# Performance work log

Hardware: AMD Instinct MI355X
Metric: run time of the kernel (lower is better)

## Reference

```python
"""Hybrid decoder layer: parallel RG-LRU branch and DSA-indexed sparse attention branch, merged by per-channel sigmoid gates (Griffin-style), followed by a causal ConvFFN; DeepNorm post-normalisation.

Inputs:  x (BATCH, SEQ, D_MODEL) float32, per-layer weights stacked on a leading DEPTH axis,
         one T5 relative-position bias table (REL_BUCKETS, N_HEADS) shared by all layers.
Output:  (BATCH, SEQ, D_MODEL).
"""
import math
import jax, jax.numpy as jnp
from jax import lax
import numpy as np

D_MODEL = 2048
BATCH = 8
SEQ = 2048
DEPTH = 1

D_RNN = D_MODEL
LRU_BLOCKS = 16
LRU_BLOCK = D_RNN // LRU_BLOCKS
LRU_CONV = 4
LRU_C = 8.0
N_HEADS = 16
HEAD_DIM = 128
IDX_HEADS = 16
IDX_DIM = 64
TOPK_MAX = 256
Q_BLOCK = 128
REL_BUCKETS = 32
REL_MAX_DIST = 128
D_FF = 3 * D_MODEL
FFN_CONV = 3
LN_EPS = 1e-5
ALPHA = (2.0 * DEPTH) ** 0.25
BETA = (8.0 * DEPTH) ** -0.25

SPLITS = (D_RNN, D_RNN, N_HEADS * HEAD_DIM, HEAD_DIM, HEAD_DIM,
          IDX_HEADS * IDX_DIM, IDX_DIM, IDX_HEADS, D_MODEL, D_MODEL)
D_IN = sum(SPLITS)
OFFSETS = tuple(int(v) for v in np.cumsum(SPLITS)[:-1])


def layer_norm(x, g, b):
    xf = x.astype(jnp.float32)
    mu = jnp.mean(xf, axis=-1, keepdims=True)
    var = jnp.mean(jnp.square(xf - mu), axis=-1, keepdims=True)
    y = (xf - mu) * lax.rsqrt(var + LN_EPS) * g.astype(jnp.float32) + b.astype(jnp.float32)
    return y.astype(x.dtype)


def causal_dwconv(x, w, b):
    width = w.shape[0]
    S = x.shape[1]
    xp = jnp.pad(x, ((0, 0), (width - 1, 0), (0, 0)))
    y = b + xp[:, 0:S] * w[0]
    for j in range(1, width):
        y = y + xp[:, j:j + S] * w[j]
    return y


def t5_bucket(rel):
    max_exact = REL_BUCKETS // 2
    nf = jnp.maximum(rel, 1).astype(jnp.float32)
    large = max_exact + (jnp.log(nf / max_exact) / math.log(REL_MAX_DIST / max_exact)
                         * (REL_BUCKETS - max_exact)).astype(jnp.int32)
    large = jnp.minimum(large, REL_BUCKETS - 1)
    return jnp.where(rel < max_exact, rel, large)


def rg_lru(x, gate_a_w, gate_a_b, gate_x_w, gate_x_b, lam):
    B, S, _ = x.shape
    xb = x.reshape(B, S, LRU_BLOCKS, LRU_BLOCK)
    r = jax.nn.sigmoid(jnp.einsum('bsnj,njk->bsnk', xb, gate_a_w).reshape(B, S, D_RNN) + gate_a_b)
    i = jax.nn.sigmoid(jnp.einsum('bsnj,njk->bsnk', xb, gate_x_w).reshape(B, S, D_RNN) + gate_x_b)
    log_a = -LRU_C * r.astype(jnp.float32) * jax.nn.softplus(-lam.astype(jnp.float32))
    a = jnp.exp(log_a)
    mult = jnp.sqrt(-jnp.expm1(2.0 * log_a))
    first = (jnp.arange(S) == 0)[None, :, None]
    mult = jnp.where(first, 1.0, mult)
    u = mult * (i * x).astype(jnp.float32)

    def combine(left, right):
        a1, b1 = left
        a2, b2 = right
        return a1 * a2, a2 * b1 + b2

    _, h = lax.associative_scan(combine, (a, u), axis=1)
    return h.astype(x.dtype)


def sparse_attention(q, k, v, qi, ki, wi, rel_bias, top_k):
    B, S, H, Dh = q.shape
    nb = S // Q_BLOCK
    qi32 = qi.astype(jnp.float32)
    ki32 = ki.astype(jnp.float32)
    wi32 = wi.astype(jnp.float32) * (IDX_HEADS ** -0.5)
    key_pos = jnp.arange(S)

    def to_blocks(t):
        return jnp.moveaxis(t.reshape((B, nb, Q_BLOCK) + t.shape[2:]), 1, 0)

    q_blocks = to_blocks(q)
    qi_blocks = to_blocks(qi32)
    wi_blocks = to_blocks(wi32)
    t_blocks = jnp.arange(S, dtype=jnp.int32).reshape(nb, Q_BLOCK)
    gather = jax.vmap(lambda tb, ib: tb[ib])

    def block_fn(args):
        q_b, qi_b, w_b, t_b = args
        dots = jnp.einsum('bthd,bsd->bths', qi_b, ki32) * (IDX_DIM ** -0.5)
        score = jnp.einsum('bths,bth->bts', jax.nn.relu(dots), w_b)
        causal = key_pos[None, :] <= t_b[:, None]
        score = jnp.where(causal[None], score, -jnp.inf)
        _, idx = lax.top_k(score, top_k)
        valid = idx <= t_b[None, :, None]
        k_sel = gather(k, idx)
        v_sel = gather(v, idx)
        logits = jnp.einsum('bthd,btkd->bhtk', q_b, k_sel).astype(jnp.float32) * (Dh ** -0.5)
        rel = t_b[None, :, None] - idx
        bias = rel_bias[t5_bucket(rel)].astype(jnp.float32)
        logits = logits + jnp.transpose(bias, (0, 3, 1, 2))
        logits = jnp.where(valid[:, None], logits, -jnp.inf)
        p = jax.nn.softmax(logits, axis=-1).astype(v.dtype)
        return jnp.einsum('bhtk,btkd->bthd', p, v_sel)

    out = lax.map(block_fn, (q_blocks, qi_blocks, wi_blocks, t_blocks))
    return jnp.moveaxis(out, 0, 1).reshape(B, S, H * Dh)


def setup_inputs(seed: int = 0) -> dict:
    key = jax.random.key(seed)
    ks = jax.random.split(key, 24)

    def nrm(k, shape, scale):
        return jax.random.normal(k, shape, jnp.float32) * scale

    u = jax.random.uniform(ks[9], (DEPTH, D_RNN), jnp.float32, minval=0.9 ** 2, maxval=0.999 ** 2)
    lru_lambda = -jnp.log(jnp.expm1(-0.5 * jnp.log(u)))
    return {
        "x": nrm(ks[0], (BATCH, SEQ, D_MODEL), 1.0),
        "w_in": nrm(ks[1], (DEPTH, D_MODEL, D_IN), D_MODEL ** -0.5),
        "lru_conv_w": nrm(ks[2], (DEPTH, LRU_CONV, D_RNN), LRU_CONV ** -0.5),
        "lru_conv_b": nrm(ks[3], (DEPTH, D_RNN), 0.01),
        "lru_gate_a_w": nrm(ks[4], (DEPTH, LRU_BLOCKS, LRU_BLOCK, LRU_BLOCK), LRU_BLOCK ** -0.5),
        "lru_gate_a_b": nrm(ks[5], (DEPTH, D_RNN), 0.01),
        "lru_gate_x_w": nrm(ks[6], (DEPTH, LRU_BLOCKS, LRU_BLOCK, LRU_BLOCK), LRU_BLOCK ** -0.5),
        "lru_gate_x_b": nrm(ks[7], (DEPTH, D_RNN), 0.01),
        "lru_lambda": lru_lambda,
        "idx_knorm_g": 1.0 + nrm(ks[10], (DEPTH, IDX_DIM), 0.01),
        "idx_knorm_b": nrm(ks[11], (DEPTH, IDX_DIM), 0.01),
        "rel_bias": nrm(ks[12], (REL_BUCKETS, N_HEADS), 0.1),
        "w_proj_lru": nrm(ks[13], (DEPTH, D_RNN, D_MODEL), D_RNN ** -0.5),
        "w_proj_attn": nrm(ks[14], (DEPTH, N_HEADS * HEAD_DIM, D_MODEL), (N_HEADS * HEAD_DIM) ** -0.5),
        "w_out": nrm(ks[15], (DEPTH, D_MODEL, D_MODEL), D_MODEL ** -0.5 * BETA),
        "ln1_g": 1.0 + nrm(ks[16], (DEPTH, D_MODEL), 0.01),
        "ln1_b": nrm(ks[17], (DEPTH, D_MODEL), 0.01),
        "ffn_w_up": nrm(ks[18], (DEPTH, D_MODEL, 2 * D_FF), D_MODEL ** -0.5),
        "ffn_conv_w": nrm(ks[19], (DEPTH, FFN_CONV, 2 * D_FF), FFN_CONV ** -0.5),
        "ffn_conv_b": nrm(ks[20], (DEPTH, 2 * D_FF), 0.01),
        "ffn_w_down": nrm(ks[21], (DEPTH, D_FF, D_MODEL), D_FF ** -0.5 * BETA),
        "ln2_g": 1.0 + nrm(ks[22], (DEPTH, D_MODEL), 0.01),
        "ln2_b": nrm(ks[23], (DEPTH, D_MODEL), 0.01),
    }


def reference(x, w_in, lru_conv_w, lru_conv_b, lru_gate_a_w, lru_gate_a_b, lru_gate_x_w, lru_gate_x_b,
              lru_lambda, idx_knorm_g, idx_knorm_b, rel_bias, w_proj_lru, w_proj_attn, w_out,
              ln1_g, ln1_b, ffn_w_up, ffn_conv_w, ffn_conv_b, ffn_w_down, ln2_g, ln2_b):
    B, S, _ = x.shape
    top_k = min(TOPK_MAX, S // 4)
    h = x
    for l in range(DEPTH):
        proj = h @ w_in[l]
        lru_x, lru_g, q, k, v, qi, ki, wi, g_lru, g_att = jnp.split(proj, OFFSETS, axis=-1)
        lru_x = causal_dwconv(lru_x, lru_conv_w[l], lru_conv_b[l])
        y_lru = jax.nn.gelu(lru_g, approximate=True) * rg_lru(
            lru_x, lru_gate_a_w[l], lru_gate_a_b[l], lru_gate_x_w[l], lru_gate_x_b[l], lru_lambda[l])
        q = q.reshape(B, S, N_HEADS, HEAD_DIM)
        qi = qi.reshape(B, S, IDX_HEADS, IDX_DIM)
        ki = layer_norm(ki, idx_knorm_g[l], idx_knorm_b[l])
        y_att = sparse_attention(q, k, v, qi, ki, wi, rel_bias, top_k)
        merged = (jax.nn.sigmoid(g_lru) * (y_lru @ w_proj_lru[l])
                  + jax.nn.sigmoid(g_att) * (y_att @ w_proj_attn[l]))
        h = layer_norm(ALPHA * h + merged @ w_out[l], ln1_g[l], ln1_b[l])
        up = causal_dwconv(h @ ffn_w_up[l], ffn_conv_w[l], ffn_conv_b[l])
        up_g, up_v = jnp.split(up, 2, axis=-1)
        ffn = (jax.nn.gelu(up_g, approximate=True) * up_v) @ ffn_w_down[l]
        h = layer_norm(ALPHA * h + ffn, ln2_g[l], ln2_b[l])
    return h
```

## Files before the change

### kernel.hip

```cpp
#include <hip/hip_runtime.h>
#include <hip/hip_cooperative_groups.h>
#include <cstdio>
#include <cstdint>
namespace cg = cooperative_groups;
namespace pg8 {
#define PG8_LAS __attribute__((address_space(3)))
typedef unsigned short bf16_t;
typedef short bf16x8 __attribute__((ext_vector_type(8)));
typedef float f32x4 __attribute__((ext_vector_type(4)));
typedef unsigned u32x4 __attribute__((ext_vector_type(4)));
constexpr int BM = 256, BK = 64, HALF = 128, HTB = HALF * BK * 2  , STAGE_BYTES = 8 * HTB, NXCD = 8, WGM = 8;

__host__ __device__ __forceinline__ int lds_byte(int r, int c) { const int st = (r >> 4) * 2 + (c >> 5), rr = r & 15, cc = c & 31, ob = rr * 64 + cc * 2; return st * 1024 + (ob ^ (((ob >> 9) & 1) << 5)); }
__host__ __device__ __forceinline__ void stage_rc(int b, int& R, int& C) { const int st = b / 1024, sb = b % 1024, swz = sb ^ (((sb >> 9) & 1) << 5); R = (st >> 1) * 16 + swz / 64; C = (st & 1) * 32 + (swz % 64) / 2; }
__host__ __device__ __forceinline__ int perm32(int rho) { const int n = rho >> 4, i = rho & 15; return 8 * (i >> 2) + 4 * n + (i & 3); }

struct Unit { int pm, pn; };
struct Gemm { const bf16_t* A; const bf16_t* Bt; int M, N, K, lda; size_t aalt; };

struct StaticOrder {
    int nM, nN, nwg, G, c;
    __host__ __device__ void init(int M, int N, int G_, int c_) { nM = M / BM; nN = N / BM; nwg = nM * nN; G = G_; c = c_; }
    __host__ __device__ bool next(int i, Unit& u) const {
        const long L = (long)i * G + c; if (L >= nwg) return false;
// ... 130 lines not shown
            asm volatile("" : "+v"(w0), "+v"(w1), "+v"(w2), "+v"(bb));
#pragma unroll
            for (int ai = 0; ai < 2; ++ai) {
#pragma unroll
                for (int m = 3; m >= 0; --m) {
                    const f32x4 cur = acc[ai][bj][m][n], prv = acc[ai][bj][m > 0 ? m - 1 : 0][n]; f32x4 o;
#pragma unroll
                    for (int k = 0; k < 4; ++k) { const float p1 = dpp_prev1(cur[k], prv[k]), p2 = dpp_prev2(cur[k], prv[k]); o[k] = bb[k] + w0[k] * p2 + w1[k] * p1 + w2[k] * cur[k]; }
                    asm volatile("" : "+v"(o));
                    acc[ai][bj][m][n] = o;
                }
            }
            if (bj == 1) {
#pragma unroll
                for (int ai = 0; ai < 2; ++ai)
#pragma unroll
                    for (int m = 0; m < 4; ++m) { const f32x4 g = acc[ai][0][m][n], v = acc[ai][1][m][n]; f32x4 o;
#pragma unroll
                        for (int k = 0; k < 4; ++k) { const float x = g[k]; const float e = __builtin_amdgcn_exp2f(-x * (2.3022082f + 0.10294324f * x * x)); o[k] = x * v[k] * __builtin_amdgcn_rcpf(1.0f + e); }
                        asm volatile("" : "+v"(o));
                        acc[ai][0][m][n] = o; }
            }
        }
        const int row0 = u.pm * BM + wr * 64 + fr;
#pragma unroll
        for (int ai = 0; ai < 2; ++ai)
#pragma unroll
            for (int m = 0; m < 4; ++m) { const f32x4 a = acc[ai][0][m][0], b = acc[ai][0][m][1];
                u32x4 w; w.x = cvt_pk_bf16(a[0], a[1]); w.y = cvt_pk_bf16(a[2], a[3]); w.z = cvt_pk_bf16(b[0], b[1]); w.w = cvt_pk_bf16(b[2], b[3]);
                *(u32x4*)(act + (size_t)(row0 + ai * HALF + m * 16) * ldact + chb) = w; }
    }
};
template <class Epi, class Sched, bool ALIGN_EPI = false, bool SP2 = false>
__device__ __forceinline__ void gemm_phase(PG8_LAS unsigned char* lds, const Gemm g, const Sched& S, const Epi& E) {
    int tid_l = threadIdx.x; asm volatile("" : "+v"(tid_l));
    const int tid = tid_l, wid = __builtin_amdgcn_readfirstlane(tid >> 6), lane = tid & 63, wr = wid >> 2, wc = wid & 3, fr = lane & 15, fq = lane >> 4;
    const int K = g.K, nt = K / BK;
    unsigned voffA[2], voffB[2];
#pragma unroll
    for (int i = 0; i < 2; ++i) { int R, C; stage_rc(tid * 16 + i * 8192, R, C); const int Rb = Epi::PERM ? ((R & ~31) + perm32(R & 31)) : R;
        voffA[i] = (unsigned)(R * g.lda + C) * 2u; voffB[i] = (unsigned)(Rb * K + C) * 2u; }
    const size_t kstep = (size_t)(BK * 2);
    const size_t hstep = (size_t)HALF * K * 2; const size_t hstepA = (size_t)HALF * g.lda * 2; const size_t tstepA = 2 * hstepA;
    const size_t tstep = 2 * hstep;
    const unsigned ldsw = (unsigned)wid * 1024u;
    const int aoff = lds_byte(wr * 64 + fr, fq * 8), boff = lds_byte(wc * 32 + fr, fq * 8);
#define PG8_SA(b, h) (((b) * 2 + (h)) * HTB)
#define PG8_SB(b, h) ((4 + (b) * 2 + (h)) * HTB)
#define PG8_STAGE(bufoff, gbase, voff) do { _Pragma("unroll") for (int _i = 0; _i < 2; ++_i) \
        __builtin_amdgcn_global_load_lds((const unsigned*)((const char*)(gbase) + (voff)[_i]), (PG8_LAS unsigned*)(lds + (bufoff) + ldsw + _i * 8192), 16, 0, 0); } while (0)
#define PG8_LDA(dst, b, h) do { _Pragma("unroll") for (int m = 0; m < 4; ++m) _Pragma("unroll") for (int k = 0; k < 2; ++k) dst[m][k] = *(const PG8_LAS bf16x8*)(lds + PG8_SA(b, h) + aoff + m * 2048 + k * 1024); } while (0)
#define PG8_LDB(dst, b, h) do { _Pragma("unroll") for (int n = 0; n < 2; ++n) _Pragma("unroll") for (int k = 0; k < 2; ++k) dst[n][k] = *(const PG8_LAS bf16x8*)(lds + PG8_SB(b, h) + boff + n * 2048 + k * 1024); } while (0)
#define PG8_MMA(ai, bj, At, Bt) do { __builtin_amdgcn_s_setprio(1); _Pragma("unroll") for (int m = 0; m < 4; ++m) _Pragma("unroll") for (int n = 0; n < 2; ++n) _Pragma("unroll") for (int k = 0; k < 2; ++k) \
        acc[ai][bj][m][n] = __builtin_amdgcn_mfma_f32_16x16x32_bf16(Bt[n][k], At[m][k], acc[ai][bj][m][n], 0, 0, 0); __builtin_amdgcn_s_setprio(0); } while (0)
#define PG8_WAIT_V(n) asm volatile("s_waitcnt vmcnt(" #n ")" ::: "memory")
#define PG8_WAIT_L(n) asm volatile("s_waitcnt lgkmcnt(" #n ")" ::: "memory")
#define PG8_BAR __builtin_amdgcn_s_barrier()
#define PG8_SCHED __builtin_amdgcn_sched_barrier(0)
    Unit cur, nxt; int ui = 0;
    if (!S.next(0, cur)) return;
    f32x4 acc[2][2][4][2];
#pragma unroll
    for (int a = 0; a < 2; ++a)
#pragma unroll
        for (int b = 0; b < 2; ++b)
#pragma unroll
            for (int m = 0; m < 4; ++m)
#pragma unroll
// ... 72 lines not shown
#undef PG8_SA
#undef PG8_SB
#undef PG8_STAGE
#undef PG8_LDA
#undef PG8_LDB
#undef PG8_MMA
#undef PG8_WAIT_V
#undef PG8_WAIT_L
#undef PG8_BAR
#undef PG8_SCHED
}
}
#define LAS __attribute__((address_space(3)))
typedef unsigned short bf16;
typedef unsigned v4u __attribute__((ext_vector_type(4)));
typedef unsigned v2u __attribute__((ext_vector_type(2)));
typedef float f32x4 __attribute__((ext_vector_type(4)));
typedef float f32x16 __attribute__((ext_vector_type(16)));
typedef short bf16x8 __attribute__((ext_vector_type(8)));
typedef short v4i16_t __attribute__((ext_vector_type(4)));
constexpr int NB = 8, S_ = 2048, D_ = 2048, T_ = NB * S_;
constexpr int NP = 11776;
constexpr int NIN = 11600;
constexpr int C_LX = 0, C_LG = 2048, C_Q = 4096, C_K = 6144, C_V = 6272, C_QI = 6400, C_KI = 7424, C_WI = 7488, C_GL = 7680, C_GA = 9728;
constexpr int FF = 6144, FF2 = 12288;
constexpr float LN_EPS = 1e-5f;
constexpr float ALPHA = 1.189207115f;
constexpr size_t MiB = 1u << 20;
constexpr size_t WS_WINT = 0, WS_XB = 48 * MiB;
constexpr size_t WS_WLA = 0, WS_WOUT = 16 * MiB, WS_WUP = 24 * MiB, WS_WDN = 72 * MiB;
constexpr size_t WS_PROJ = 112 * MiB;
constexpr size_t WS_KIN = 480 * MiB;
constexpr size_t WS_H1B = 112 * MiB, WS_ACT = 176 * MiB, WS_HEAD = 368 * MiB, WS_TAIL = 400 * MiB;
constexpr size_t WS_END = 482 * MiB;
constexpr int LDS_BYTES = 147456;

__device__ __forceinline__ float bf_lo(unsigned u) { return __uint_as_float(u << 16); }
__device__ __forceinline__ float bf_hi(unsigned u) { return __uint_as_float(u & 0xffff0000u); }
__device__ __forceinline__ float bf1(bf16 h) { return __uint_as_float(((unsigned)h) << 16); }
__device__ __forceinline__ unsigned f2bf(float f) { unsigned u = __float_as_uint(f); return (u + 0x7fffu + ((u >> 16) & 1u)) >> 16; }
__device__ __forceinline__ unsigned pk2(float lo, float hi) { return pg8::cvt_pk_bf16(lo, hi); }
__device__ __forceinline__ float sigmoidf_(float x) { return __builtin_amdgcn_rcpf(1.0f + __expf(-x)); }
__device__ __forceinline__ float gelu_t(float x) { const float e = __builtin_amdgcn_exp2f(-x * (2.3022082f + 0.10294324f * x * x)); return x * __builtin_amdgcn_rcpf(1.0f + e); }
__device__ __forceinline__ float wave_sum(float v) {
#pragma unroll
    for (int o = 1; o < 64; o <<= 1) v += __shfl_xor(v, o);
    return v;
}
struct P {
    const float *x, *w_in, *lru_conv_w, *lru_conv_b, *ga_w, *ga_b, *gx_w, *gx_b, *lam, *kn_g, *kn_b, *rel_bias, *w_pl, *w_pa, *w_out, *ln1_g, *ln1_b, *w_up, *fc_w, *fc_b, *w_dn, *ln2_g, *ln2_b;
    float* out; unsigned char* ws;
};
template <class MapN>
__device__ __forceinline__ void transpose_item(const float* W, int N, bf16* WT, int ldk, int koff, LAS float* scr, int kb, int nb, int lane, MapN map) {
    const int k0 = 64 * kb, n0 = 32 * nb; const int nn = n0 + (lane & 31);
#pragma unroll 8
    for (int i = 0; i < 32; ++i) { const int kk = 2 * i + (lane >> 5); scr[kk * 33 + (lane & 31)] = nn < N ? W[(size_t)(k0 + kk) * N + nn] : 0.f; }
    asm volatile("s_waitcnt lgkmcnt(0)" ::: "memory");
    const int c = lane & 7;
#pragma unroll
    for (int j = 0; j < 4; ++j) { const int n = (lane >> 3) + 8 * j; const LAS float* s = scr + (8 * c) * 33 + n;
        v4u o; o.x = pk2(s[0 * 33], s[1 * 33]); o.y = pk2(s[2 * 33], s[3 * 33]); o.z = pk2(s[4 * 33], s[5 * 33]); o.w = pk2(s[6 * 33], s[7 * 33]);
        if (n0 + n < N) *(v4u*)(WT + (size_t)map(n0 + n) * ldk + koff + k0 + 8 * c) = o; }
    asm volatile("s_waitcnt lgkmcnt(0)" ::: "memory");
}
struct MapId { __device__ __forceinline__ int operator()(int n) const { return n; } };
struct MapPair { int sel; __device__ __forceinline__ int operator()(int n) const { return 512 * (n >> 8) + 256 * sel + (n & 255); } };
struct MapIn { __device__ __forceinline__ int operator()(int n) const { return n < 7504 ? n : n + 176; } };
struct MapUp { __device__ __forceinline__ int operator()(int n) const { const int v = n >= FF ? 1 : 0, j = n - v * FF; return 256 * (j >> 7) + 128 * v + (j & 127); } };

__device__ __forceinline__ void phase0(const P& p, LAS unsigned char* lds, int gw, int NGW, int lane, int wave) {
    LAS float* scr = (LAS float*)(lds + wave * 16384);
    bf16* winT = (bf16*)(p.ws + WS_WINT);
    constexpr int NBLK = (NIN + 31) / 32;
    for (int it = gw; it < 32 * NBLK; it += NGW) transpose_item(p.w_in, NIN, winT, D_, 0, scr, it / NBLK, it % NBLK, lane, MapIn());
    for (int i = gw * 64 + lane; i < 176 * D_ / 8; i += NGW * 64) *(v4u*)(winT + (size_t)7504 * D_ + (size_t)i * 8) = (v4u){0u, 0u, 0u, 0u};
    bf16* xb = (bf16*)(p.ws + WS_XB);
    for (size_t i = (size_t)gw * 64 + lane; i < (size_t)T_ * D_ / 8; i += (size_t)NGW * 64) {
        const f32x4 a = *(const f32x4*)(p.x + i * 8), b = *(const f32x4*)(p.x + i * 8 + 4);
        v4u o; o.x = pk2(a[0], a[1]); o.y = pk2(a[2], a[3]); o.z = pk2(b[0], b[1]); o.w = pk2(b[2], b[3]);
// ... 19 lines not shown
        const float mu = wave_sum(v) * (1.f / 64.f); const float d = v - mu; const float var = wave_sum(d * d) * (1.f / 64.f);
        kin[(size_t)t * 64 + lane] = (bf16)f2bf(d * __builtin_amdgcn_rsqf(var + LN_EPS) * g + bta);
    }
}
__device__ __forceinline__ void ln_rows(float* io, bf16* ob, const float* gam, const float* bet, int gw, int NGW, int lane) {
    for (int t = gw; t < T_; t += NGW) {
        f32x4* r = (f32x4*)(io + (size_t)t * D_) + lane; f32x4 v[8]; float s = 0.f;
#pragma unroll
        for (int j = 0; j < 8; ++j) { v[j] = r[64 * j]; s += (v[j][0] + v[j][1]) + (v[j][2] + v[j][3]); }
        const float mu = wave_sum(s) * (1.f / D_); float q = 0.f;
#pragma unroll
        for (int j = 0; j < 8; ++j) { v[j] = v[j] - mu; q += (v[j][0] * v[j][0] + v[j][1] * v[j][1]) + (v[j][2] * v[j][2] + v[j][3] * v[j][3]); }
        const float rstd = 1.0f / sqrtf(wave_sum(q) * (1.f / D_) + LN_EPS);
#pragma unroll
        for (int j = 0; j < 8; ++j) { const f32x4 g = *((const f32x4*)gam + lane + 64 * j), b = *((const f32x4*)bet + lane + 64 * j); const f32x4 o = v[j] * rstd * g + b; r[64 * j] = o;
            if (ob) { v2u w; w.x = pk2(o[0], o[1]); w.y = pk2(o[2], o[3]); *(v2u*)(ob + (size_t)t * D_ + 4 * (lane + 64 * j)) = w; } }
    }
}
__device__ __forceinline__ void ffn_fixup(const P& p, int gtid, int NT) {
    const float* head = (const float*)(p.ws + WS_HEAD); const float* tail = (const float*)(p.ws + WS_TAIL); bf16* act = (bf16*)(p.ws + WS_ACT);
    for (int i = gtid; i < (T_ / 64) * 2 * FF; i += NT) {
        const int j = i % FF, gr = i / FF, r = gr & 1, G = gr >> 1; const int tc = 256 * (j >> 7) + (j & 127);
        const bool first = (G & 31) == 0;
        float o2[2];
#pragma unroll
        for (int v = 0; v < 2; ++v) { const int c = tc + 128 * v, ch = j + v * FF;
            const float h0 = head[((size_t)G * 2 + 0) * FF2 + c], h1 = head[((size_t)G * 2 + 1) * FF2 + c];
            const float t0 = first ? 0.f : tail[((size_t)(G - 1) * 2 + 0) * FF2 + c], t1 = first ? 0.f : tail[((size_t)(G - 1) * 2 + 1) * FF2 + c];
            const float x0 = r ? h1 : h0, x1 = r ? h0 : t1, x2 = r ? t1 : t0;
            o2[v] = p.fc_b[ch] + p.fc_w[ch] * x2 + p.fc_w[FF2 + ch] * x1 + p.fc_w[2 * FF2 + ch] * x0; }
        act[(size_t)(G * 64 + r) * FF + j] = (bf16)f2bf(gelu_t(o2[0]) * o2[1]);
    }
}
__device__ __forceinline__ void lru_unit(const P& p, LAS unsigned char* lds, int u, int tid, int lane, int wave) {
    constexpr int XA_P = 272;
    constexpr int GT_P = 132;
    LAS unsigned char* XA = lds;
    LAS float* XC = (LAS float*)(lds + 34816);
    LAS float* GT = (LAS float*)(lds + 67584);
    LAS float* SEGA = (LAS float*)(lds + 135168);
    LAS float* SEGH = SEGA + 512;
    LAS float* CAR = SEGH + 512;
    const int b = u >> 5, n = (u & 31) >> 1, half = u & 1, cin0 = 128 * n, cout0 = cin0 + 64 * half;
    bf16* proj = (bf16*)(p.ws + WS_PROJ);
    const int fr = lane & 15, fq = lane >> 4;
    bf16x8 Bf[4];
    { const float* Wg = (wave < 4 ? p.ga_w : p.gx_w) + (size_t)n * 128 * 128 + 64 * half + 16 * (wave & 3) + fr;
#pragma unroll
      for (int s = 0; s < 4; ++s) { unsigned w[4];
#pragma unroll
          for (int jj = 0; jj < 4; ++jj) w[jj] = pk2(Wg[(size_t)(32 * s + 8 * fq + 2 * jj) * 128], Wg[(size_t)(32 * s + 8 * fq + 2 * jj + 1) * 128]);
          Bf[s] = __builtin_bit_cast(bf16x8, (v4u){w[0], w[1], w[2], w[3]}); } }
    const int c = tid & 63, seg = tid >> 6;
    const float ba = p.ga_b[cout0 + c], bx = p.gx_b[cout0 + c];
    const float sp8 = -8.0f * log1pf(__expf(-p.lam[cout0 + c]));
    if (tid < 128) CAR[tid] = 0.f;
    const int cg8 = tid & 15, tg = tid >> 4;
    for (int ch = 0; ch < S_ / 128; ++ch) {
        const int tc0 = ch * 128;
        {
            float wj[4][8], bb[8];
#pragma unroll
            for (int j = 0; j < 4; ++j) { const f32x4 a = *(const f32x4*)(p.lru_conv_w + j * D_ + cin0 + 8 * cg8), d = *(const f32x4*)(p.lru_conv_w + j * D_ + cin0 + 8 * cg8 + 4);
#pragma unroll
                for (int e = 0; e < 4; ++e) { wj[j][e] = a[e]; wj[j][4 + e] = d[e]; } }
            { const f32x4 a = *(const f32x4*)(p.lru_conv_b + cin0 + 8 * cg8), d = *(const f32x4*)(p.lru_conv_b + cin0 + 8 * cg8 + 4);
// ... 11 lines not shown
#pragma unroll
                for (int e = 0; e < 8; ++e) o[e] = bb[e] + wj[0][e] * xr[q][e] + wj[1][e] * xr[q + 1][e] + wj[2][e] * xr[q + 2][e] + wj[3][e] * xr[q + 3][e];
                const int tok = 4 * tg + q;
                v4u w; w.x = pk2(o[0], o[1]); w.y = pk2(o[2], o[3]); w.z = pk2(o[4], o[5]); w.w = pk2(o[6], o[7]);
                *(LAS v4u*)(XA + tok * XA_P + cg8 * 16) = w;
                if ((cg8 >> 3) == half) { LAS float* xc = XC + tok * 64 + 8 * (cg8 & 7); *(LAS f32x4*)xc = (f32x4){o[0], o[1], o[2], o[3]}; *(LAS f32x4*)(xc + 4) = (f32x4){o[4], o[5], o[6], o[7]}; } }
        }
        bf16 lg[16];
#pragma unroll
        for (int k = 0; k < 16; ++k) lg[k] = proj[(size_t)(b * S_ + tc0 + 16 * seg + k) * NP + C_LG + cout0 + c];
        __syncthreads();
#pragma unroll
        for (int rt = 0; rt < 8; ++rt) { f32x4 acc = (f32x4){0.f, 0.f, 0.f, 0.f};
#pragma unroll
            for (int s = 0; s < 4; ++s) { const bf16x8 a = *(const LAS bf16x8*)(XA + (16 * rt + fr) * XA_P + (32 * s + 8 * fq) * 2); acc = __builtin_amdgcn_mfma_f32_16x16x32_bf16(a, Bf[s], acc, 0, 0, 0); }
#pragma unroll
            for (int i = 0; i < 4; ++i) GT[(16 * rt + 4 * fq + i) * GT_P + 16 * wave + fr] = acc[i]; }
        __syncthreads();
        float av[16], uv[16]; float hl = 0.f, Al = 1.f;
#pragma unroll
        for (int k = 0; k < 16; ++k) { const int tok = 16 * seg + k;
            const float r = sigmoidf_(GT[tok * GT_P + c] + ba), ii = sigmoidf_(GT[tok * GT_P + 64 + c] + bx);
            const float a = __expf(sp8 * r); float mult = sqrtf(fmaxf(1.0f - a * a, 0.f)); if (tc0 + tok == 0) mult = 1.0f;
            const float uu = mult * ii * XC[tok * 64 + c];
            av[k] = a; uv[k] = uu; hl = a * hl + uu; Al *= a; }
        SEGA[seg * 64 + c] = Al; SEGH[seg * 64 + c] = hl;
        __syncthreads();
        float cin = CAR[(ch & 1) * 64 + c];
        for (int s2 = 0; s2 < seg; ++s2) cin = SEGA[s2 * 64 + c] * cin + SEGH[s2 * 64 + c];
        if (seg == 7) CAR[((ch + 1) & 1) * 64 + c] = Al * cin + hl;
        float h = cin;
#pragma unroll
        for (int k = 0; k < 16; ++k) { h = av[k] * h + uv[k];
            proj[(size_t)(b * S_ + tc0 + 16 * seg + k) * NP + C_LG + cout0 + c] = (bf16)f2bf(gelu_t(bf1(lg[k])) * h); }
    }
    __syncthreads();
}
constexpr int A_VT = 0, VT_P = 288, A_LIST = 73728, A_BUCK = 81920, A_BIAS = 83968;
__device__ __forceinline__ unsigned offb(unsigned row, unsigned ch) { return 256u * row + 16u * (ch ^ (((row & 3) << 2) | ((row >> 2) & 3))); }
__device__ __forceinline__ void dsa_tables(const P& p, LAS unsigned char* lds, int tid) {
    LAS unsigned char* BUCK = lds + A_BUCK; LAS float* BIAS = (LAS float*)(lds + A_BIAS);
    for (int rel = tid; rel < S_; rel += 512) { int bk;
        if (rel < 16) bk = rel; else { const float nf = (float)rel; int lg = 16 + (int)(logf(nf / 16.0f) / 2.0794415416798357f * 16.0f); bk = lg < 31 ? lg : 31; }
        BUCK[rel] = (unsigned char)bk; }
    BIAS[tid] = p.rel_bias[tid];
    __syncthreads();
}
__device__ __forceinline__ void dsa_unit(const P& p, LAS unsigned char* lds, int b, int tg, int lane, int wave) {
    bf16* proj = (bf16*)(p.ws + WS_PROJ); const bf16* kin = (const bf16*)(p.ws + WS_KIN);
    LAS unsigned short* LIST = (LAS unsigned short*)(lds + A_LIST) + wave * 512;
    LAS unsigned char* VT = lds + A_VT + wave * (32 * VT_P);
    const LAS unsigned char* BUCK = lds + A_BUCK; const LAS float* BIAS = (const LAS float*)(lds + A_BIAS);
    const int t0 = 16 * tg + 2 * wave;
    const size_t rowb = (size_t)b * S_;
    unsigned scr[64];
#ifdef DSA_NOIDX
#pragma unroll
    for (int j = 0; j < 64; ++j) scr[j] = lane * j;
#else
    {
        const int r = lane & 31, kh = lane >> 5;
        const int atok = t0 + ((r >> 2) & 1), ahead = 4 * (r >> 3) + (r & 3);
        bf16x8 Aq[4];
        { const bf16* qp = proj + (rowb + atok) * NP + C_QI + ahead * 64 + 32 * kh;
#pragma unroll
          for (int s = 0; s < 4; ++s) Aq[s] = *(const bf16x8*)(qp + 8 * s); }
        float wv[16];
        { const bf16* wp = proj + (rowb + t0 + kh) * NP + C_WI; const v4u w0 = *(const v4u*)wp, w1 = *(const v4u*)(wp + 8);
#pragma unroll
          for (int k = 0; k < 4; ++k) { wv[2 * k] = bf_lo(w0[k]) * 0.03125f; wv[2 * k + 1] = bf_hi(w0[k]) * 0.03125f; wv[8 + 2 * k] = bf_lo(w1[k]) * 0.03125f; wv[9 + 2 * k] = bf_hi(w1[k]) * 0.03125f; } }
        const int mytok = t0 + kh;
        const int ngrp = (t0 + 1) / 256 + 1;
#pragma unroll
        for (int g8 = 0; g8 < 8; ++g8) {
            if (g8 < ngrp) {
                bf16x8 kb[2][4];
                const bf16* kp = kin + (rowb + 32 * (g8 * 8) + r) * 64 + 32 * kh;
                asm volatile("" : "+v"(kp));
#pragma unroll
                for (int s = 0; s < 4; ++s) kb[0][s] = *(const bf16x8*)(kp + 8 * s);
#pragma unroll
                for (int j = 0; j < 8; ++j) { const int blk = g8 * 8 + j, key = 32 * blk + r;
                    if (j < 7) { kp += 32 * 64; asm volatile("" : "+v"(kp));
#pragma unroll
                        for (int s = 0; s < 4; ++s) kb[(j + 1) & 1][s] = *(const bf16x8*)(kp + 8 * s); }
                    f32x16 acc;
#pragma unroll
                    for (int e = 0; e < 16; ++e) acc[e] = 0.f;
#pragma unroll
                    for (int s = 0; s < 4; ++s) acc = __builtin_amdgcn_mfma_f32_32x32x16_bf16(Aq[s], kb[j & 1][s], acc, 0, 0, 0);
                    float sc = 0.f;
#pragma unroll
                    for (int e = 0; e < 16; ++e) sc += wv[e] * fmaxf(acc[e], 0.f);
                    const unsigned ub = __float_as_uint(sc); const unsigned mono = ub ^ ((ub >> 31) ? 0xFFFFFFFFu : 0x80000000u);
                    unsigned sv = key <= mytok ? mono : 0u; asm volatile("" : "+v"(sv)); scr[blk] = sv;
                    __builtin_amdgcn_sched_barrier(0); }
            } else {
#pragma unroll
                for (int j = 0; j < 8; ++j) scr[g8 * 8 + j] = 0u;
            }
        }
    }
#endif
    {
        unsigned T = 0u;
        for (int bit = 31; bit >= 0; --bit) {
            const unsigned cand = T | (1u << bit); int clo = 0, chi = 0;
#pragma unroll
            for (int j = 0; j < 64; ++j) { const unsigned long long m = __ballot(scr[j] >= cand); clo += __popc((unsigned)m); chi += __popc((unsigned)(m >> 32)); }
            if ((lane < 32 ? clo : chi) >= 256) T = cand;
// ... 33 lines not shown
                for (int s = 0; s < 4; ++s) asm volatile("" : "+v"(kf[g4][s]));
                f32x4 a = (f32x4){0.f, 0.f, 0.f, 0.f};
#pragma unroll
                for (int s = 0; s < 4; ++s) a = __builtin_amdgcn_mfma_f32_16x16x32_bf16(kf[g4][s], Qf[s], a, 0, 0, 0);
                asm volatile("" : "+v"(a)); sr[4 * gq + g4] = a; }
        }
        float mx = -INFINITY;
#ifndef DSA_NOSM
#pragma unroll
        for (int g = 0; g < 16; ++g) { const v2u i4 = *(const LAS v2u*)(list + 16 * g + 4 * fq);
#pragma unroll
            for (int i = 0; i < 4; ++i) { const unsigned id = (i & 1) ? (i4[i >> 1] >> 16) : (i4[i >> 1] & 0xffffu); const bool ok = id != 0xFFFFu;
                const int rel = ok ? tok - (int)id : 0; const int bk = BUCK[rel];
                const float lg = ok ? sr[g][i] * 0.08838834764831845f + BIAS[bk * 16 + fr] : -INFINITY; sr[g][i] = lg; mx = fmaxf(mx, lg); }
            if (g & 1) __builtin_amdgcn_sched_barrier(0); }
#endif
        mx = fmaxf(mx, __shfl_xor(mx, 16)); mx = fmaxf(mx, __shfl_xor(mx, 32));
        float sum = 0.f;
#pragma unroll
        for (int g = 0; g < 16; ++g)
#pragma unroll
            for (int i = 0; i < 4; ++i) { const float e = __expf(sr[g][i] - mx); sr[g][i] = e; sum += e; }
        sum += __shfl_xor(sum, 16); sum += __shfl_xor(sum, 32);
        const float inv = 1.0f / sum;
        v4u pbs[8];
#pragma unroll
        for (int c8 = 0; c8 < 8; ++c8) { pbs[c8].x = pk2(sr[2 * c8][0], sr[2 * c8][1]); pbs[c8].y = pk2(sr[2 * c8][2], sr[2 * c8][3]); pbs[c8].z = pk2(sr[2 * c8 + 1][0], sr[2 * c8 + 1][1]); pbs[c8].w = pk2(sr[2 * c8 + 1][2], sr[2 * c8 + 1][3]); asm volatile("" : "+v"(pbs[c8])); }
        f32x4 O[8];
#pragma unroll
        for (int c = 0; c < 8; ++c) O[c] = (f32x4){0.f, 0.f, 0.f, 0.f};
#ifndef DSA_NOPV
        LAS unsigned char* VTw = VT + fq * VT_P + fr * 16;
        LAS unsigned char* VTr = VT + (8 * fq + ((lane_a & 15) >> 2)) * VT_P + 8 * (lane_a & 3);
#pragma unroll
        for (int c8 = 0; c8 < 8; ++c8) {
            asm volatile("" ::: "memory");
            { v4u vreg[8];
#pragma unroll
              for (int i = 0; i < 8; ++i) { const int rho = 4 * i + fq;
                const unsigned id = list[16 * (2 * c8 + ((rho >> 2) & 1)) + 4 * (rho >> 3) + (rho & 3)]; const unsigned key = id == 0xFFFFu ? 0u : id;
                vreg[i] = *(const v4u*)(proj + (rowb + key) * NP + C_V + 8 * fr); }
#pragma unroll
              for (int i = 0; i < 8; ++i) { asm volatile("" : "+v"(vreg[i])); *(LAS v4u*)(VTw + i * (4 * VT_P)) = vreg[i]; } }
            asm volatile("s_waitcnt lgkmcnt(0)" ::: "memory");
            const bf16x8 pb = __builtin_bit_cast(bf16x8, pbs[c8]);
#pragma unroll
            for (int c = 0; c < 8; ++c) {
                const v4i16_t x0 = __builtin_amdgcn_ds_read_tr16_b64_v4i16((LAS v4i16_t*)(VTr + 32 * c)), x1 = __builtin_amdgcn_ds_read_tr16_b64_v4i16((LAS v4i16_t*)(VTr + 4 * VT_P + 32 * c));
                bf16x8 va; va[0] = x0[0]; va[1] = x0[1]; va[2] = x0[2]; va[3] = x0[3]; va[4] = x1[0]; va[5] = x1[1]; va[6] = x1[2]; va[7] = x1[3];
                O[c] = __builtin_amdgcn_mfma_f32_16x16x32_bf16(va, pb, O[c], 0, 0, 0); }
            asm volatile("s_waitcnt lgkmcnt(0)" ::: "memory");
        }
#endif
        bf16* op = proj + (rowb + tok) * NP + C_Q + fr * 128 + 4 * fq;
#pragma unroll
        for (int c = 0; c < 8; ++c) { v2u w; w.x = pk2(O[c][0] * inv, O[c][1] * inv); w.y = pk2(O[c][2] * inv, O[c][3] * inv); *(v2u*)(op + 16 * c) = w; }
    }
#endif
}
#ifndef PHM
#define PHM 0xFFFF
#endif
#define GEMM_PHASE(EpiT, g, E) do { pg8::StaticOrder S_; S_.init((g).M, (g).N, G, (int)blockIdx.x); pg8::gemm_phase<EpiT, pg8::StaticOrder, true, true>(lds, g, S_, E); } while (0)
__global__ void __launch_bounds__(512, 2) fwd_kernel(P p) {
    extern __shared__ __attribute__((aligned(16))) unsigned char lds_raw[];
    LAS unsigned char* lds = (LAS unsigned char*)lds_raw;
    cg::grid_group grid = cg::this_grid();
    const int G = gridDim.x, NGW = G * 8;
#define TIDS() int tid = threadIdx.x; asm volatile("" : "+v"(tid)); const int lane = tid & 63, wave = __builtin_amdgcn_readfirstlane(tid >> 6), gw = blockIdx.x * 8 + wave; (void)gw; (void)lane
    bf16* proj = (bf16*)(p.ws + WS_PROJ);
#if PHM & 1
    { TIDS(); phase0(p, lds, gw, NGW, lane, wave); }
#endif
    grid.sync();
#if PHM & 2
    { pg8::Gemm g{(const bf16*)(p.ws + WS_XB), (const bf16*)(p.ws + WS_WINT), T_, NP, D_, D_, 0}; pg8::EpiBf16<0> E{proj, NP, nullptr, 0, 0, 1.f}; GEMM_PHASE(pg8::EpiBf16<0>, g, E); }
#endif
    grid.sync();
#if PHM & 4
    { TIDS(); phase15(p, lds, gw, NGW, lane, wave); }
#endif
    grid.sync();
#if PHM & 8
    { TIDS(); for (int u = blockIdx.x; u < 256; u += G) lru_unit(p, lds, u, tid, lane, wave); }
#endif
#if PHM & 16
    { TIDS(); dsa_tables(p, lds, tid);
    for (int w = blockIdx.x; w < 256; w += G) { const int b = w >> 5, j = w & 31;
#pragma unroll 1
        for (int q = 0; q < 4; ++q) { const int tg = q == 0 ? j : q == 1 ? 63 - j : q == 2 ? 64 + j : 127 - j; dsa_unit(p, lds, b, tg, lane, wave); } } }
#endif
    grid.sync();
#if PHM & 32
    { pg8::Gemm g{proj + C_LG, (const bf16*)(p.ws + WS_WLA), T_, 2 * D_, D_, NP, (size_t)D_ * 2}; pg8::EpiMerge E{proj, NP, C_GL, C_GA, p.out, D_, proj, NP};
      pg8::PairOrder S_; S_.init(T_, D_, G, (int)blockIdx.x); pg8::gemm_phase<pg8::EpiMerge, pg8::PairOrder, true, true>(lds, g, S_, E); }
#endif
    grid.sync();
#if PHM & 64
    { pg8::Gemm g{proj, (const bf16*)(p.ws + WS_WOUT), T_, D_, D_, NP, 0}; pg8::EpiResid E{p.x, p.out, D_, ALPHA}; GEMM_PHASE(pg8::EpiResid, g, E); }
#endif
    grid.sync();
    { TIDS(); ln_rows(p.out, (bf16*)(p.ws + WS_H1B), p.ln1_g, p.ln1_b, gw, NGW, lane); }
    grid.sync();
#if PHM & 128
    { pg8::Gemm g{(const bf16*)(p.ws + WS_H1B), (const bf16*)(p.ws + WS_WUP), T_, FF2, D_, D_, 0}; pg8::EpiGeglu E{(bf16*)(p.ws + WS_ACT), FF, p.fc_w, p.fc_b, (float*)(p.ws + WS_HEAD), (float*)(p.ws + WS_TAIL), FF}; GEMM_PHASE(pg8::EpiGeglu, g, E); }
#endif
    grid.sync();
    { TIDS(); ffn_fixup(p, blockIdx.x * 512 + tid, G * 512); }
    grid.sync();
#if PHM & 256
    { pg8::Gemm g{(const bf16*)(p.ws + WS_ACT), (const bf16*)(p.ws + WS_WDN), T_, D_, FF, FF, 0}; pg8::EpiResid E{p.out, p.out, D_, ALPHA}; GEMM_PHASE(pg8::EpiResid, g, E); }
#endif
    grid.sync();
    { TIDS(); ln_rows(p.out, nullptr, p.ln2_g, p.ln2_b, gw, NGW, lane); }
}

extern "C" void kernel_launch(void* const* d_in, const int* in_sizes, int n_in, void* d_out, int out_size, void* d_ws, size_t ws_size, hipStream_t stream) {
    static int grid = 0;
    if (grid == 0) {
        if (n_in != 23 || out_size != T_ * D_ || ws_size < WS_END) { fprintf(stderr, "kernel_launch: unexpected shapes (n_in %d out %d ws %zu)\n", n_in, out_size, ws_size); grid = -1; return; }
        int dev = 0, cus = 0, per_cu = 0;
        (void)hipGetDevice(&dev); (void)hipDeviceGetAttribute(&cus, hipDeviceAttributeMultiprocessorCount, dev);
        (void)hipFuncSetAttribute((const void*)fwd_kernel, hipFuncAttributeMaxDynamicSharedMemorySize, LDS_BYTES);
        if (hipOccupancyMaxActiveBlocksPerMultiprocessor(&per_cu, (const void*)fwd_kernel, 512, LDS_BYTES) != hipSuccess || per_cu < 1) per_cu = 1;
        (void)hipGetLastError();
        grid = cus * per_cu;
    }
    if (grid < 0) return;
    P p{};
    const float** pp = (const float**)&p;
    for (int i = 0; i < 23; ++i) pp[i] = (const float*)d_in[i];
    p.out = (float*)d_out; p.ws = (unsigned char*)d_ws;
    void* args[] = {&p};
    hipError_t e = hipLaunchCooperativeKernel((const void*)fwd_kernel, dim3(grid), dim3(512), args, LDS_BYTES, stream);
    if (e != hipSuccess) fprintf(stderr, "cooperative launch failed: %s (grid %d)\n", hipGetErrorString(e), grid);
}
```

Baseline: 3.302 ms.

## Replace cooperative grid.sync with hierarchical per-XCD atomic barrier and prefetch V rows

Swaps the cooperative-groups grid barrier for a custom two-level barrier: blocks first arrive on a per-XCD counter, then one representative per XCD arrives on a top-level counter. The aim is to cut cross-die atomic traffic and barrier latency at each of the many phase boundaries. It also software-pipelines the V-row gathers in the sparse attention PV loop by loading the next chunk while the current one runs through MFMA, and adds compile-time-disabled duplicate-phase probe hooks. In exchange it needs a memset of control words on each launch and spin loops with a timeout fallback, which carries correctness risk if the timeout is hit.

```diff
diff --git a/kernel.hip b/kernel.hip
--- a/kernel.hip
+++ b/kernel.hip
@@ -186,8 +186,8 @@
     }
 };
 template <class Epi, class Sched, bool ALIGN_EPI = false, bool SP2 = false>
-__device__ __forceinline__ void gemm_phase(PG8_LAS unsigned char* lds, const Gemm g, const Sched& S, const Epi& E) {
-    int tid_l = threadIdx.x; asm volatile("" : "+v"(tid_l));
+__device__ __forceinline__ void gemm_phase(PG8_LAS unsigned char* lds, const Gemm g, const Sched& S, const Epi& E, int tid_in) {
+    int tid_l = tid_in; asm volatile("" : "+v"(tid_l));
     const int tid = tid_l, wid = __builtin_amdgcn_readfirstlane(tid >> 6), lane = tid & 63, wr = wid >> 2, wc = wid & 3, fr = lane & 15, fq = lane >> 4;
     const int K = g.K, nt = K / BK;
     unsigned voffA[2], voffB[2];
@@ -326,7 +326,8 @@
 constexpr size_t WS_PROJ = 112 * MiB;
 constexpr size_t WS_KIN = 480 * MiB;
 constexpr size_t WS_H1B = 112 * MiB, WS_ACT = 176 * MiB, WS_HEAD = 368 * MiB, WS_TAIL = 400 * MiB;
-constexpr size_t WS_END = 482 * MiB;
+constexpr size_t WS_CTL = 482 * MiB;
+constexpr size_t WS_END = 483 * MiB;
 constexpr int LDS_BYTES = 147456;
 
 __device__ __forceinline__ float bf_lo(unsigned u) { return __uint_as_float(u << 16); }
@@ -340,6 +341,73 @@
 #pragma unroll
     for (int o = 1; o < 64; o <<= 1) v += __shfl_xor(v, o);
     return v;
+}
+#define XB_TMO      128
+#define XB_XCNT(j)  (256  + 64 * (j))
+#define XB_XSUB(j)  (1280 + 64 * (j))
+#define XB_XGEN(j)  (2304 + 64 * (j))
+#define XB_TOP      3328
+#define XB_TOPGEN   3392
+#define XCD_BAR_WORDS 3456
+#define XB_SPIN_CAP (1u << 18)
+
+__device__ __forceinline__ unsigned xb_ld(unsigned* p)              { return __hip_atomic_load(p, __ATOMIC_RELAXED, __HIP_MEMORY_SCOPE_AGENT); }
+__device__ __forceinline__ unsigned xb_add(unsigned* p, unsigned v) { return __hip_atomic_fetch_add(p, v, __ATOMIC_RELAXED, __HIP_MEMORY_SCOPE_AGENT); }
+__device__ __forceinline__ unsigned xb_xcc_id() { return (unsigned)__builtin_amdgcn_s_getreg((3 << 11) | 20) & 0xFu; }
+#define XB_SPIN(cond, bar) do { unsigned _sp = 0; while (cond) { __builtin_amdgcn_s_sleep(1); \
+    if ((++_sp & 255u) == 0u) { if (xb_ld(&(bar)[XB_TMO])) break; if (_sp > XB_SPIN_CAP) { atomicAdd(&(bar)[XB_TMO], 1u); break; } } } } while (0)
+
+struct XcdBarrier {
+    unsigned* bar; unsigned x;
+    volatile LAS unsigned* st;
+};
+
+__device__ __forceinline__ XcdBarrier xcd_barrier_post(unsigned* bar, volatile LAS unsigned* st, int tid) {
+    XcdBarrier b; b.bar = bar; b.x = xb_xcc_id(); b.st = st;
+    if (tid == 0) (void)xb_add(&bar[XB_XCNT(b.x)], 1u);
+    return b;
+}
+__device__ __forceinline__ void xcd_barrier_complete(unsigned* bar, unsigned x, unsigned& nloc, unsigned& nx) {
+    const unsigned G = gridDim.x * gridDim.y * gridDim.z;
+    unsigned sum, cnt, mine, sp = 0u;
+    for (;;) {
+        sum = 0u; cnt = 0u; mine = 0u;
+#pragma unroll
+        for (unsigned j = 0; j < 16; ++j) { const unsigned c = xb_ld(&bar[XB_XCNT(j)]); sum += c; cnt += (c > 0u) ? 1u : 0u; mine = (j == x) ? c : mine; }
+        if (sum == G) break;
+        __builtin_amdgcn_s_sleep(1);
+        if ((++sp & 255u) == 0u) { if (xb_ld(&bar[XB_TMO])) break; if (sp > XB_SPIN_CAP) { atomicAdd(&bar[XB_TMO], 1u); break; } }
+    }
+    nloc = mine > 0u ? mine : 1u; nx = cnt > 0u ? cnt : 1u;
+}
+
+__device__ __forceinline__ void xcd_barrier(const XcdBarrier& b, int tid) {
+    asm volatile("s_waitcnt vmcnt(0)" ::: "memory");
+    __syncthreads();
+    if (tid == 0) {
+        unsigned* bar = b.bar;
+        __builtin_amdgcn_s_waitcnt(0);
+        unsigned nloc = b.st[0], nx = b.st[1];
+        if (nloc == 0u) { xcd_barrier_complete(bar, b.x, nloc, nx); b.st[0] = nloc; b.st[1] = nx; }
+        const unsigned old = xb_add(&bar[XB_XSUB(b.x)], 1u);
+        const unsigned gen = old / nloc;
+        if (old + 1u == (gen + 1u) * nloc) {
+            __builtin_amdgcn_fence(__ATOMIC_RELEASE, "agent");
+            asm volatile("s_waitcnt vmcnt(0)" ::: "memory");
+            const unsigned og = xb_add(&bar[XB_TOP], 1u);
+            const unsigned tg = og / nx;
+            if (og + 1u == (tg + 1u) * nx) xb_add(&bar[XB_TOPGEN], 1u);
+            else XB_SPIN(xb_ld(&bar[XB_TOPGEN]) == tg, bar);
+            __builtin_amdgcn_fence(__ATOMIC_ACQUIRE, "agent");
+            xb_add(&bar[XB_XGEN(b.x)], 1u);
+            asm volatile("s_waitcnt vmcnt(0)" ::: "memory");
+        } else {
+            XB_SPIN(xb_ld(&bar[XB_XGEN(b.x)]) == gen, bar);
+            __builtin_amdgcn_fence(__ATOMIC_ACQUIRE, "agent");
+            asm volatile("s_waitcnt vmcnt(0)" ::: "memory");
+        }
+    }
+    __syncthreads();
 }
 struct P {
     const float *x, *w_in, *lru_conv_w, *lru_conv_b, *ga_w, *ga_b, *gx_w, *gx_b, *lam, *kn_g, *kn_b, *rel_bias, *w_pl, *w_pa, *w_out, *ln1_g, *ln1_b, *w_up, *fc_w, *fc_b, *w_dn, *ln2_g, *ln2_b;
@@ -425,6 +493,7 @@
         act[(size_t)(G * 64 + r) * FF + j] = (bf16)f2bf(gelu_t(o2[0]) * o2[1]);
     }
 }
+template <bool STORE>
 __device__ __forceinline__ void lru_unit(const P& p, LAS unsigned char* lds, int u, int tid, int lane, int wave) {
     constexpr int XA_P = 272;
     constexpr int GT_P = 132;
@@ -502,7 +571,7 @@
         float h = cin;
 #pragma unroll
         for (int k = 0; k < 16; ++k) { h = av[k] * h + uv[k];
-            proj[(size_t)(b * S_ + tc0 + 16 * seg + k) * NP + C_LG + cout0 + c] = (bf16)f2bf(gelu_t(bf1(lg[k])) * h); }
+            const bf16 yv = (bf16)f2bf(gelu_t(bf1(lg[k])) * h); if (STORE || yv == 0x1234) proj[(size_t)(b * S_ + tc0 + 16 * seg + k) * NP + C_LG + cout0 + c] = yv; }
     }
     __syncthreads();
 }
@@ -516,6 +585,7 @@
     BIAS[tid] = p.rel_bias[tid];
     __syncthreads();
 }
+template <bool STORE>
 __device__ __forceinline__ void dsa_unit(const P& p, LAS unsigned char* lds, int b, int tg, int lane, int wave) {
     bf16* proj = (bf16*)(p.ws + WS_PROJ); const bf16* kin = (const bf16*)(p.ws + WS_KIN);
     LAS unsigned short* LIST = (LAS unsigned short*)(lds + A_LIST) + wave * 512;
@@ -545,7 +615,8 @@
         for (int g8 = 0; g8 < 8; ++g8) {
             if (g8 < ngrp) {
                 bf16x8 kb[2][4];
-                const bf16* kp = kin + (rowb + 32 * (g8 * 8) + r) * 64 + 32 * kh;
+                int l2 = lane; asm volatile("" : "+v"(l2));
+                const bf16* kp = kin + (rowb + 32 * (g8 * 8) + (l2 & 31)) * 64 + 32 * (l2 >> 5);
                 asm volatile("" : "+v"(kp));
 #pragma unroll
                 for (int s = 0; s < 4; ++s) kb[0][s] = *(const bf16x8*)(kp + 8 * s);
@@ -645,42 +716,61 @@
 #ifndef DSA_NOPV
         LAS unsigned char* VTw = VT + fq * VT_P + fr * 16;
         LAS unsigned char* VTr = VT + (8 * fq + ((lane_a & 15) >> 2)) * VT_P + 8 * (lane_a & 3);
+        v4u vreg[8];
+#pragma unroll
+        for (int i = 0; i < 8; ++i) { const int rho = 4 * i + fq;
+            const unsigned id = list[16 * ((rho >> 2) & 1) + 4 * (rho >> 3) + (rho & 3)]; const unsigned key = id == 0xFFFFu ? 0u : id;
+            vreg[i] = *(const v4u*)(proj + (rowb + key) * NP + C_V + 8 * fr); }
 #pragma unroll
         for (int c8 = 0; c8 < 8; ++c8) {
             asm volatile("" ::: "memory");
-            { v4u vreg[8];
-#pragma unroll
-              for (int i = 0; i < 8; ++i) { const int rho = 4 * i + fq;
-                const unsigned id = list[16 * (2 * c8 + ((rho >> 2) & 1)) + 4 * (rho >> 3) + (rho & 3)]; const unsigned key = id == 0xFFFFu ? 0u : id;
-                vreg[i] = *(const v4u*)(proj + (rowb + key) * NP + C_V + 8 * fr); }
-#pragma unroll
-              for (int i = 0; i < 8; ++i) { asm volatile("" : "+v"(vreg[i])); *(LAS v4u*)(VTw + i * (4 * VT_P)) = vreg[i]; } }
+#pragma unroll
+            for (int i = 0; i < 8; ++i) { asm volatile("" : "+v"(vreg[i])); *(LAS v4u*)(VTw + i * (4 * VT_P)) = vreg[i]; }
             asm volatile("s_waitcnt lgkmcnt(0)" ::: "memory");
+            if (c8 < 7) {
+#pragma unroll
+                for (int i = 0; i < 8; ++i) { const int rho = 4 * i + fq;
+                    const unsigned id = list[16 * (2 * (c8 + 1) + ((rho >> 2) & 1)) + 4 * (rho >> 3) + (rho & 3)]; const unsigned key = id == 0xFFFFu ? 0u : id;
+                    vreg[i] = *(const v4u*)(proj + (rowb + key) * NP + C_V + 8 * fr); }
+            }
             const bf16x8 pb = __builtin_bit_cast(bf16x8, pbs[c8]);
 #pragma unroll
             for (int c = 0; c < 8; ++c) {
                 const v4i16_t x0 = __builtin_amdgcn_ds_read_tr16_b64_v4i16((LAS v4i16_t*)(VTr + 32 * c)), x1 = __builtin_amdgcn_ds_read_tr16_b64_v4i16((LAS v4i16_t*)(VTr + 4 * VT_P + 32 * c));
                 bf16x8 va; va[0] = x0[0]; va[1] = x0[1]; va[2] = x0[2]; va[3] = x0[3]; va[4] = x1[0]; va[5] = x1[1]; va[6] = x1[2]; va[7] = x1[3];
-                O[c] = __builtin_amdgcn_mfma_f32_16x16x32_bf16(va, pb, O[c], 0, 0, 0); }
+                O[c] = __builtin_amdgcn_mfma_f32_16x16x32_bf16(va, pb, O[c], 0, 0, 0); if (c == 3) __builtin_amdgcn_sched_barrier(0); }
             asm volatile("s_waitcnt lgkmcnt(0)" ::: "memory");
         }
 #endif
         bf16* op = proj + (rowb + tok) * NP + C_Q + fr * 128 + 4 * fq;
 #pragma unroll
-        for (int c = 0; c < 8; ++c) { v2u w; w.x = pk2(O[c][0] * inv, O[c][1] * inv); w.y = pk2(O[c][2] * inv, O[c][3] * inv); *(v2u*)(op + 16 * c) = w; }
+        for (int c = 0; c < 8; ++c) { v2u w; w.x = pk2(O[c][0] * inv, O[c][1] * inv); w.y = pk2(O[c][2] * inv, O[c][3] * inv); if (STORE || w.x == 0x12345678u) *(v2u*)(op + 16 * c) = w; }
     }
 #endif
 }
 #ifndef PHM
 #define PHM 0xFFFF
 #endif
-#define GEMM_PHASE(EpiT, g, E) do { pg8::StaticOrder S_; S_.init((g).M, (g).N, G, (int)blockIdx.x); pg8::gemm_phase<EpiT, pg8::StaticOrder, true, true>(lds, g, S_, E); } while (0)
+#ifndef DUP_P1
+#define DUP_P1 0
+#endif
+#ifndef DUP_LRU
+#define DUP_LRU 0
+#endif
+#ifndef DUP_DSA
+#define DUP_DSA 0
+#endif
+#define GBAR() do { TIDS(); XcdBarrier b2_ = bar; asm volatile("" : "+s"(b2_.x)); xcd_barrier(b2_, tid); } while (0)
+#define GEMM_PHASE(EpiT, g, E) do { pg8::StaticOrder S_; S_.init((g).M, (g).N, G, (int)blockIdx.x); TIDS(); pg8::gemm_phase<EpiT, pg8::StaticOrder, true, true>(lds, g, S_, E, tid); } while (0)
 __global__ void __launch_bounds__(512, 2) fwd_kernel(P p) {
     extern __shared__ __attribute__((aligned(16))) unsigned char lds_raw[];
     LAS unsigned char* lds = (LAS unsigned char*)lds_raw;
     cg::grid_group grid = cg::this_grid();
     const int G = gridDim.x, NGW = G * 8;
-#define TIDS() int tid = threadIdx.x; asm volatile("" : "+v"(tid)); const int lane = tid & 63, wave = __builtin_amdgcn_readfirstlane(tid >> 6), gw = blockIdx.x * 8 + wave; (void)gw; (void)lane
+    const int wave_s = __builtin_amdgcn_readfirstlane((int)(threadIdx.x >> 6));
+    if (threadIdx.x < 2) ((LAS unsigned*)(lds + LDS_BYTES - 256))[threadIdx.x] = 0u;
+    XcdBarrier bar = xcd_barrier_post((unsigned*)(p.ws + WS_CTL), (volatile LAS unsigned*)(lds + LDS_BYTES - 256), (int)threadIdx.x);
+#define TIDS() unsigned om_ = 0xFFFFFFFFu; asm volatile("" : "+s"(om_)); int tid = wave_s * 64 + (int)__builtin_amdgcn_mbcnt_hi(om_, __builtin_amdgcn_mbcnt_lo(om_, 0u)); const int lane = tid & 63, wave = wave_s, gw = blockIdx.x * 8 + wave; (void)gw; (void)lane
     bf16* proj = (bf16*)(p.ws + WS_PROJ);
 #if PHM & 1
     { TIDS(); phase0(p, lds, gw, NGW, lane, wave); }
@@ -689,42 +779,55 @@
 #if PHM & 2
     { pg8::Gemm g{(const bf16*)(p.ws + WS_XB), (const bf16*)(p.ws + WS_WINT), T_, NP, D_, D_, 0}; pg8::EpiBf16<0> E{proj, NP, nullptr, 0, 0, 1.f}; GEMM_PHASE(pg8::EpiBf16<0>, g, E); }
 #endif
-    grid.sync();
+    GBAR();
+#if DUP_P1
+    { pg8::Gemm g{(const bf16*)(p.ws + WS_XB), (const bf16*)(p.ws + WS_WINT), T_, NP, D_, D_, 0}; pg8::EpiBf16<0> E{proj, NP, nullptr, 0, 0, 1.f}; GEMM_PHASE(pg8::EpiBf16<0>, g, E); }
+    GBAR();
+#endif
 #if PHM & 4
     { TIDS(); phase15(p, lds, gw, NGW, lane, wave); }
 #endif
-    grid.sync();
+    GBAR();
+#if DUP_LRU
+    { TIDS(); for (int u = blockIdx.x; u < 256; u += G) lru_unit<false>(p, lds, u, tid, lane, wave); }
+#endif
+#if DUP_DSA
+    { TIDS(); dsa_tables(p, lds, tid);
+    for (int w = blockIdx.x; w < 256; w += G) { const int b = w >> 5, j = w & 31;
+#pragma unroll 1
+        for (int q = 0; q < 4; ++q) { const int tg = q == 0 ? j : q == 1 ? 63 - j : q == 2 ? 64 + j : 127 - j; dsa_unit<false>(p, lds, b, tg, lane, wave); } } __syncthreads(); }
+#endif
 #if PHM & 8
-    { TIDS(); for (int u = blockIdx.x; u < 256; u += G) lru_unit(p, lds, u, tid, lane, wave); }
+    { TIDS(); for (int u = blockIdx.x; u < 256; u += G) lru_unit<true>(p, lds, u, tid, lane, wave); }
 #endif
 #if PHM & 16
     { TIDS(); dsa_tables(p, lds, tid);
     for (int w = blockIdx.x; w < 256; w += G) { const int b = w >> 5, j = w & 31;
 #pragma unroll 1
-        for (int q = 0; q < 4; ++q) { const int tg = q == 0 ? j : q == 1 ? 63 - j : q == 2 ? 64 + j : 127 - j; dsa_unit(p, lds, b, tg, lane, wave); } } }
-#endif
-    grid.sync();
+        for (int q = 0; q < 4; ++q) { const int tg = q == 0 ? j : q == 1 ? 63 - j : q == 2 ? 64 + j : 127 - j; dsa_unit<true>(p, lds, b, tg, lane, wave); } } }
+#endif
+    GBAR();
 #if PHM & 32
     { pg8::Gemm g{proj + C_LG, (const bf16*)(p.ws + WS_WLA), T_, 2 * D_, D_, NP, (size_t)D_ * 2}; pg8::EpiMerge E{proj, NP, C_GL, C_GA, p.out, D_, proj, NP};
-      pg8::PairOrder S_; S_.init(T_, D_, G, (int)blockIdx.x); pg8::gemm_phase<pg8::EpiMerge, pg8::PairOrder, true, true>(lds, g, S_, E); }
-#endif
-    grid.sync();
+      pg8::PairOrder S_; S_.init(T_, D_, G, (int)blockIdx.x); TIDS(); pg8::gemm_phase<pg8::EpiMerge, pg8::PairOrder, true, true>(lds, g, S_, E, tid); }
+#endif
+    GBAR();
 #if PHM & 64
     { pg8::Gemm g{proj, (const bf16*)(p.ws + WS_WOUT), T_, D_, D_, NP, 0}; pg8::EpiResid E{p.x, p.out, D_, ALPHA}; GEMM_PHASE(pg8::EpiResid, g, E); }
 #endif
-    grid.sync();
+    GBAR();
     { TIDS(); ln_rows(p.out, (bf16*)(p.ws + WS_H1B), p.ln1_g, p.ln1_b, gw, NGW, lane); }
-    grid.sync();
+    GBAR();
 #if PHM & 128
     { pg8::Gemm g{(const bf16*)(p.ws + WS_H1B), (const bf16*)(p.ws + WS_WUP), T_, FF2, D_, D_, 0}; pg8::EpiGeglu E{(bf16*)(p.ws + WS_ACT), FF, p.fc_w, p.fc_b, (float*)(p.ws + WS_HEAD), (float*)(p.ws + WS_TAIL), FF}; GEMM_PHASE(pg8::EpiGeglu, g, E); }
 #endif
-    grid.sync();
+    GBAR();
     { TIDS(); ffn_fixup(p, blockIdx.x * 512 + tid, G * 512); }
-    grid.sync();
+    GBAR();
 #if PHM & 256
     { pg8::Gemm g{(const bf16*)(p.ws + WS_ACT), (const bf16*)(p.ws + WS_WDN), T_, D_, FF, FF, 0}; pg8::EpiResid E{p.out, p.out, D_, ALPHA}; GEMM_PHASE(pg8::EpiResid, g, E); }
 #endif
-    grid.sync();
+    GBAR();
     { TIDS(); ln_rows(p.out, nullptr, p.ln2_g, p.ln2_b, gw, NGW, lane); }
 }
 
@@ -740,6 +843,7 @@
         grid = cus * per_cu;
     }
     if (grid < 0) return;
+    (void)hipMemsetAsync((char*)d_ws + WS_CTL, 0, 16384, stream);
     P p{};
     const float** pp = (const float**)&p;
     for (int i = 0; i < 23; ++i) pp[i] = (const float*)d_in[i];
```

New measurement: 3.080 ms. 6.7% less time.
